# Performance work log

Hardware: AMD Instinct MI355X
Metric: run time of the kernel (lower is better)

## Reference

```python
import jax
import jax.numpy as jnp
from jax import lax

D_MODEL = 2048
BATCH = 2
SEQ = 4096
DEPTH = 2
DEC_BATCH = 4
DEC_SEQ = 2048

GRID_W = 64
PLE_DIM = 256
D_FF = 4 * D_MODEL
ROPE_THETA = 10000.0
EPS = 1e-6

MLA_HEADS = 8
MLA_NOPE = 128
MLA_ROPE = 64
MLA_QK = MLA_NOPE + MLA_ROPE
MLA_V = 128
Q_LORA = 512
KV_LORA = 256
MLA_QBLOCK = 128

NA_HEADS = 8
NA_HEAD_DIM = 128
NA_KH_MAX = 8
NA_KW = 16

SWA_HEADS = 16
SWA_KV_HEADS = 4
SWA_HEAD_DIM = 128
SWA_WINDOW = 128
SWA_BLOCK = 128

EVEN_IN = Q_LORA + KV_LORA + MLA_ROPE + 3 * NA_HEADS * NA_HEAD_DIM
EVEN_MIX = MLA_HEADS * MLA_V + NA_HEADS * NA_HEAD_DIM
ODD_IN = (SWA_HEADS + 2 * SWA_KV_HEADS) * SWA_HEAD_DIM
ODD_MIX = SWA_HEADS * SWA_HEAD_DIM
N_EVEN = (DEPTH + 1) // 2
N_ODD = DEPTH // 2


def rms_norm(x, g):
    xf = x.astype(jnp.float32)
    y = xf * lax.rsqrt(jnp.mean(xf * xf, axis=-1, keepdims=True) + EPS)
    return (y * g.astype(jnp.float32)).astype(x.dtype)


def rope_tables(T, dim):
    inv_freq = 1.0 / (ROPE_THETA ** (jnp.arange(0, dim, 2, dtype=jnp.float32) / dim))
    ang = jnp.arange(T, dtype=jnp.float32)[:, None] * inv_freq[None, :]
    return jnp.cos(ang), jnp.sin(ang)


def apply_rope(x, cos, sin):
    half = x.shape[-1] // 2
    x1, x2 = x[..., :half], x[..., half:]
    c = cos[:, None, :].astype(x.dtype)
    s = sin[:, None, :].astype(x.dtype)
    return jnp.concatenate([x1 * c - x2 * s, x2 * c + x1 * s], axis=-1)


def mla_attention(q_lat, kv_lat, k_rope, q_a_norm, w_q_b, kv_a_norm, w_kv_b,
                  q_nope_norm, q_rope_norm, k_nope_norm, k_rope_norm):
    B, T, _ = q_lat.shape
    q = (rms_norm(q_lat, q_a_norm) @ w_q_b).reshape(B, T, MLA_HEADS, MLA_QK)
    kv = (rms_norm(kv_lat, kv_a_norm) @ w_kv_b).reshape(B, T, MLA_HEADS, MLA_NOPE + MLA_V)
    cos, sin = rope_tables(T, MLA_ROPE)
    q_nope = rms_norm(q[..., :MLA_NOPE], q_nope_norm)
    q_rope = apply_rope(rms_norm(q[..., MLA_NOPE:], q_rope_norm), cos, sin)
    k_nope = rms_norm(kv[..., :MLA_NOPE], k_nope_norm)
    v = kv[..., MLA_NOPE:]
    k_r = apply_rope(rms_norm(k_rope, k_rope_norm)[:, :, None, :], cos, sin)[:, :, 0, :]
    scale = MLA_QK ** -0.5
    nb = T // MLA_QBLOCK
    qn_blocks = q_nope.reshape(B, nb, MLA_QBLOCK, MLA_HEADS, MLA_NOPE).transpose(1, 0, 2, 3, 4)
    qr_blocks = q_rope.reshape(B, nb, MLA_QBLOCK, MLA_HEADS, MLA_ROPE).transpose(1, 0, 2, 3, 4)

    def attend_block(blk):
        qn, qr = blk
        s = jnp.einsum('bqhd,bkhd->bhqk', qn, k_nope) + jnp.einsum('bqhd,bkd->bhqk', qr, k_r)
        p = jax.nn.softmax(s.astype(jnp.float32) * scale, axis=-1).astype(v.dtype)
        return jnp.einsum('bhqk,bkhd->bqhd', p, v)

    o = lax.map(attend_block, (qn_blocks, qr_blocks))
    return o.transpose(1, 0, 2, 3, 4).reshape(B, T, MLA_HEADS * MLA_V)


def neighbourhood_attention(q, k, v, rpb):
    B, T, H, dh = q.shape
    rows = T // GRID_W
    kh = min(NA_KH_MAX, rows)
    col = jnp.arange(GRID_W)
    c_start = jnp.clip(col - NA_KW // 2, 0, GRID_W - NA_KW)
    kcol = c_start[:, None] + jnp.arange(NA_KW)[None, :]
    dc_idx = kcol - col[:, None] + (NA_KW - 1)
    scale = dh ** -0.5
    q_rows = q.reshape(B, rows, GRID_W, H, dh).transpose(1, 0, 2, 3, 4)

    def row_block(args):
        r, q_row = args
        r_start = jnp.clip(r - kh // 2, 0, rows - kh)
        krow = r_start + jnp.arange(kh)
        idx = krow[None, :, None] * GRID_W + kcol[:, None, :]
        kg = k[:, idx]
        vg = v[:, idx]
        dr_idx = krow - r + (NA_KH_MAX - 1)
        bias = rpb[:, dr_idx[None, :, None], dc_idx[:, None, :]]
        s = jnp.einsum('bwhd,bwijhd->bhwij', q_row, kg).astype(jnp.float32) * scale
        s = s + bias[None].astype(jnp.float32)
        p = jax.nn.softmax(s.reshape(B, H, GRID_W, kh * NA_KW), axis=-1)
        p = p.reshape(B, H, GRID_W, kh, NA_KW).astype(v.dtype)
        return jnp.einsum('bhwij,bwijhd->bwhd', p, vg)

    o = lax.map(row_block, (jnp.arange(rows), q_rows))
    return o.transpose(1, 0, 2, 3, 4).reshape(B, T, H * dh)


def sliding_window_attention(q, k, v, sinks):
    B, T, H, dh = q.shape
    hkv = k.shape[2]
    G = H // hkv
    nb = T // SWA_BLOCK
    qb = q.reshape(B, nb, SWA_BLOCK, hkv, G, dh)
    pad = ((0, 0), (SWA_BLOCK, SWA_BLOCK), (0, 0), (0, 0))
    kp = jnp.pad(k, pad).reshape(B, nb + 2, SWA_BLOCK, hkv, dh)
    vp = jnp.pad(v, pad).reshape(B, nb + 2, SWA_BLOCK, hkv, dh)
    kw = jnp.concatenate([kp[:, :-2], kp[:, 1:-1], kp[:, 2:]], axis=2)
    vw = jnp.concatenate([vp[:, :-2], vp[:, 1:-1], vp[:, 2:]], axis=2)
    qpos = jnp.arange(T).reshape(nb, SWA_BLOCK)
    kpos = (jnp.arange(nb)[:, None] - 1) * SWA_BLOCK + jnp.arange(3 * SWA_BLOCK)[None, :]
    mask = ((jnp.abs(qpos[:, :, None] - kpos[:, None, :]) <= SWA_WINDOW)
            & (kpos[:, None, :] >= 0) & (kpos[:, None, :] < T))
    scale = dh ** -0.5
    s = jnp.einsum('bnqkgd,bnskd->bnkgqs', qb, kw).astype(jnp.float32) * scale
    s = jnp.where(mask[None, :, None, None], s, -jnp.inf)
    sink = jnp.broadcast_to(sinks.astype(jnp.float32).reshape(hkv, G)[None, None, :, :, None, None],
                            s.shape[:-1] + (1,))
    p = jax.nn.softmax(jnp.concatenate([s, sink], axis=-1), axis=-1)[..., :-1]
    o = jnp.einsum('bnkgqs,bnskd->bnqkgd', p.astype(v.dtype), vw)
    return o.reshape(B, T, H * dh)


def even_mixer(h, w_in, q_a_norm, w_q_b, kv_a_norm, w_kv_b, q_nope_norm, q_rope_norm,
               k_nope_norm, k_rope_norm, na_q_norm, na_k_norm, na_rpb, w_out):
    B, T, _ = h.shape
    z = h @ w_in
    o1 = Q_LORA
    o2 = o1 + KV_LORA
    o3 = o2 + MLA_ROPE
    na_w = NA_HEADS * NA_HEAD_DIM
    o4 = o3 + na_w
    o5 = o4 + na_w
    mla_out = mla_attention(z[..., :o1], z[..., o1:o2], z[..., o2:o3], q_a_norm, w_q_b,
                            kv_a_norm, w_kv_b, q_nope_norm, q_rope_norm, k_nope_norm, k_rope_norm)
    nq = rms_norm(z[..., o3:o4].reshape(B, T, NA_HEADS, NA_HEAD_DIM), na_q_norm)
    nk = rms_norm(z[..., o4:o5].reshape(B, T, NA_HEADS, NA_HEAD_DIM), na_k_norm)
    nv = z[..., o5:].reshape(B, T, NA_HEADS, NA_HEAD_DIM)
    na_out = neighbourhood_attention(nq, nk, nv, na_rpb)
    return jnp.concatenate([mla_out, na_out], axis=-1) @ w_out


def odd_mixer(h, w_in, q_norm, k_norm, sinks, w_out):
    B, T, _ = h.shape
    z = h @ w_in
    nq = SWA_HEADS * SWA_HEAD_DIM
    nkv = SWA_KV_HEADS * SWA_HEAD_DIM
    q = rms_norm(z[..., :nq].reshape(B, T, SWA_HEADS, SWA_HEAD_DIM), q_norm)
    k = rms_norm(z[..., nq:nq + nkv].reshape(B, T, SWA_KV_HEADS, SWA_HEAD_DIM), k_norm)
    v = z[..., nq + nkv:].reshape(B, T, SWA_KV_HEADS, SWA_HEAD_DIM)
    cos, sin = rope_tables(T, SWA_HEAD_DIM)
    q = apply_rope(q, cos, sin)
    k = apply_rope(k, cos, sin)
    return sliding_window_attention(q, k, v, sinks) @ w_out


def squared_relu_mlp(h, w_up, w_down):
    a = jax.nn.relu(h @ w_up)
    return (a * a) @ w_down


def per_layer_embedding(x, p_i, w_gate, w_proj, g):
    return jax.nn.sigmoid(x @ w_gate) * rms_norm(p_i @ w_proj, g)


def setup_inputs(seed: int = 0) -> dict:
    key = jax.random.key(seed)
    ks = list(jax.random.split(key, 40))

    def nrm(shape, scale):
        return jax.random.normal(ks.pop(), shape, jnp.float32) * scale

    def gain(shape):
        return 1.0 + 0.1 * jax.random.normal(ks.pop(), shape, jnp.float32)

    D = D_MODEL
    return {
        'x_prompt': nrm((BATCH, SEQ, D), 1.0),
        'x_sample': nrm((DEC_BATCH, DEC_SEQ, D), 1.0),
        'p_prompt': nrm((DEPTH, BATCH, SEQ, PLE_DIM), 1.0),
        'p_sample': nrm((DEPTH, DEC_BATCH, DEC_SEQ, PLE_DIM), 1.0),
        'attn_norm': gain((DEPTH, D)),
        'mlp_norm': gain((DEPTH, D)),
        'w_up': nrm((DEPTH, D, D_FF), D ** -0.5),
        'w_down': nrm((DEPTH, D_FF, D), D_FF ** -0.5),
        'ple_gate': nrm((DEPTH, D, D), D ** -0.5),
        'ple_proj': nrm((DEPTH, PLE_DIM, D), PLE_DIM ** -0.5),
        'ple_norm': gain((DEPTH, D)),
        'ev_w_in': nrm((N_EVEN, D, EVEN_IN), D ** -0.5),
        'mla_q_a_norm': gain((N_EVEN, Q_LORA)),
        'mla_w_q_b': nrm((N_EVEN, Q_LORA, MLA_HEADS * MLA_QK), Q_LORA ** -0.5),
        'mla_kv_a_norm': gain((N_EVEN, KV_LORA)),
        'mla_w_kv_b': nrm((N_EVEN, KV_LORA, MLA_HEADS * (MLA_NOPE + MLA_V)), KV_LORA ** -0.5),
        'mla_q_nope_norm': gain((N_EVEN, MLA_NOPE)),
        'mla_q_rope_norm': gain((N_EVEN, MLA_ROPE)),
        'mla_k_nope_norm': gain((N_EVEN, MLA_NOPE)),
        'mla_k_rope_norm': gain((N_EVEN, MLA_ROPE)),
        'na_q_norm': gain((N_EVEN, NA_HEAD_DIM)),
        'na_k_norm': gain((N_EVEN, NA_HEAD_DIM)),
        'na_rpb': nrm((N_EVEN, NA_HEADS, 2 * NA_KH_MAX - 1, 2 * NA_KW - 1), 0.5),
        'ev_w_out': nrm((N_EVEN, EVEN_MIX, D), EVEN_MIX ** -0.5),
        'od_w_in': nrm((N_ODD, D, ODD_IN), D ** -0.5),
        'swa_q_norm': gain((N_ODD, SWA_HEAD_DIM)),
        'swa_k_norm': gain((N_ODD, SWA_HEAD_DIM)),
        'swa_sinks': nrm((N_ODD, SWA_HEADS), 1.0),
        'od_w_out': nrm((N_ODD, ODD_MIX, D), ODD_MIX ** -0.5),
    }


def reference(x_prompt, x_sample, p_prompt, p_sample, attn_norm, mlp_norm, w_up, w_down,
              ple_gate, ple_proj, ple_norm, ev_w_in, mla_q_a_norm, mla_w_q_b, mla_kv_a_norm,
              mla_w_kv_b, mla_q_nope_norm, mla_q_rope_norm, mla_k_nope_norm, mla_k_rope_norm,
              na_q_norm, na_k_norm, na_rpb, ev_w_out, od_w_in, swa_q_norm, swa_k_norm,
              swa_sinks, od_w_out):
    def run(x, p):
        for i in range(DEPTH):
            j = i // 2
            h = rms_norm(x, attn_norm[i])
            if i % 2 == 0:
                mix = even_mixer(h, ev_w_in[j], mla_q_a_norm[j], mla_w_q_b[j], mla_kv_a_norm[j],
                                 mla_w_kv_b[j], mla_q_nope_norm[j], mla_q_rope_norm[j],
                                 mla_k_nope_norm[j], mla_k_rope_norm[j], na_q_norm[j],
                                 na_k_norm[j], na_rpb[j], ev_w_out[j])
            else:
                mix = odd_mixer(h, od_w_in[j], swa_q_norm[j], swa_k_norm[j], swa_sinks[j],
                                od_w_out[j])
            x = x + mix
            x = x + squared_relu_mlp(rms_norm(x, mlp_norm[i]), w_up[i], w_down[i])
            x = x + per_layer_embedding(x, p[i], ple_gate[i], ple_proj[i], ple_norm[i])
        return x

    y_prompt = run(x_prompt, p_prompt)
    y_sample = run(x_sample, p_sample)
    return (y_prompt, y_sample)
```

## Files before the change

kernel.hip:

```cpp
#include <hip/hip_runtime.h>
#include <hip/hip_cooperative_groups.h>
#include <cstdio>
namespace cg = cooperative_groups;

#define LAS __attribute__((address_space(3)))
typedef unsigned short bf16_t;
typedef short bf16x8 __attribute__((ext_vector_type(8)));
typedef float f32x4 __attribute__((ext_vector_type(4)));
typedef float f32x16 __attribute__((ext_vector_type(16)));
typedef unsigned u32x4 __attribute__((ext_vector_type(4)));
typedef unsigned u32x2 __attribute__((ext_vector_type(2)));
typedef short s16x4 __attribute__((ext_vector_type(4)));

constexpr int M = 16384, D = 2048, DFF = 8192;
constexpr int EV_IN = 3904, EV_INP = 4096, OD_IN = 3072;
constexpr float EPS = 1e-6f;
constexpr float LOG2E = 1.4426950408889634f;
constexpr int NTHREADS = 512, NWAVES = 8;
constexpr int LDS_BYTES = 136 * 1024;
#ifndef ONLY
#define ONLY 0xffffffff
#endif
#define PH(b) (((ONLY) >> (b)) & 1u)
#ifndef REP_CONV
#define REP_CONV 1
#endif
#ifndef REP_ATT
#define REP_ATT 1
#endif
#define REP_MLA 1
#define REP_NA 1
#define REP_SWA 1
#ifndef REP_PREP
#define REP_PREP 1
#endif

enum { I_XP = 0, I_XS, I_PP, I_PS, I_ATTN_NORM, I_MLP_NORM, I_WUP, I_WDOWN, I_PLE_GATE, I_PLE_PROJ, I_PLE_NORM, I_EV_WIN, I_QA_NORM, I_WQB, I_KVA_NORM,
       I_WKVB, I_QNOPE_NORM, I_QROPE_NORM, I_KNOPE_NORM, I_KROPE_NORM, I_NAQ_NORM, I_NAK_NORM, I_RPB, I_EV_WOUT, I_OD_WIN, I_SWAQ_NORM, I_SWAK_NORM, I_SINKS, I_OD_WOUT, N_IN };

struct Params { const float* in[N_IN]; float* out; unsigned char* ws; };
typedef const Params __attribute__((address_space(4)))* KP;
#define KARG(name) KP name = (KP)__builtin_amdgcn_kernarg_segment_ptr(); asm volatile("" : "+s"(name))

constexpr size_t MiB = 1024 * 1024;
constexpr size_t W_UP = 0, W_DOWN = 32 * MiB, W_GATE = 64 * MiB, W_PROJ = 72 * MiB, W_MIX = 73 * MiB;
constexpr size_t W_EVIN = W_MIX, W_QB = W_MIX + 16 * MiB, W_KVB = W_QB + 3 * MiB / 2, W_EVOUT = W_KVB + 1 * MiB;
constexpr size_t W_ODIN = W_MIX, W_ODOUT = W_MIX + 12 * MiB;
constexpr size_t WS_H = 100 * MiB, WS_E = 164 * MiB, WS_PB = 228 * MiB, WS_BIG = 236 * MiB, WS_MISC = 492 * MiB;
constexpr size_t WS_BAR = WS_MISC + 512 * 1024;
constexpr size_t WS_SS = WS_MISC;
constexpr size_t WS_ROPE64 = WS_MISC + 1 * MiB, WS_ROPE128 = WS_MISC + 2 * MiB, W_GATE1 = WS_MISC + 4 * MiB, WS_PB1 = WS_MISC + 12 * MiB, WS_END = WS_MISC + 20 * MiB;
constexpr size_t B_H2 = WS_BIG + 192 * MiB;
constexpr size_t B_Z = WS_BIG;
constexpr size_t B_Q1 = WS_BIG, B_KV1 = WS_BIG + 48 * MiB;
constexpr size_t B_NQ = WS_BIG + 128 * MiB, B_NK = WS_BIG + 160 * MiB, B_NVT = WS_BIG + 192 * MiB;
constexpr size_t B_QN = WS_BIG + 224 * MiB, B_KVN = WS_BIG + 240 * MiB, B_KR = WS_BIG + 248 * MiB;
constexpr size_t B_OCAT0 = WS_BIG;
constexpr size_t HE_QM = WS_H, HE_KM = WS_H + 48 * MiB, HE_VTM = WS_H + 96 * MiB;
constexpr size_t B_SQ = WS_BIG + 96 * MiB, B_SK = WS_BIG + 160 * MiB, B_SVT = WS_BIG + 176 * MiB, B_OCAT1 = WS_BIG + 192 * MiB;
constexpr size_t B_ACT = WS_BIG;

__device__ __forceinline__ unsigned cvt_pk_bf16(float lo, float hi) { unsigned r; asm volatile("v_cvt_pk_bf16_f32 %0, %1, %2" : "=v"(r) : "v"(lo), "v"(hi)); return r; }
__device__ __forceinline__ float bf2f(unsigned short b) { return __uint_as_float(((unsigned)b) << 16); }
__device__ __forceinline__ float bflo(unsigned w) { return __uint_as_float(w << 16); }
__device__ __forceinline__ float bfhi(unsigned w) { return __uint_as_float(w & 0xffff0000u); }
__device__ __forceinline__ unsigned short f2bf(float f) { return (unsigned short)(cvt_pk_bf16(f, 0.f) & 0xffffu); }
__device__ __forceinline__ float wave_sum(float v) {
#pragma unroll
    for (int o = 1; o < 64; o <<= 1) v += __shfl_xor(v, o);
    return v;
}
template <int W> __device__ __forceinline__ float group_sum(float v) {
#pragma unroll
    for (int o = 1; o < W; o <<= 1) v += __shfl_xor(v, o);
    return v;
}
__device__ __forceinline__ unsigned dpp_ror8(unsigned x) { return (unsigned)__builtin_amdgcn_update_dpp(0, (int)x, 0x128, 0xf, 0xf, false); }
__device__ __forceinline__ int tok_pos(int tok) { return tok < 8192 ? (tok & 4095) : (tok & 2047); }


#define XB_TMO      128
#define XB_XCNT(j)  (256  + 64 * (j))
#define XB_XSUB(j)  (1280 + 64 * (j))
#define XB_XGEN(j)  (2304 + 64 * (j))
#define XB_TOP      3328
#define XB_TOPGEN   3392
#define XCD_BAR_WORDS 3456
#define XB_SPIN_CAP (1u << 18)
__device__ __forceinline__ unsigned xb_ld(unsigned* p)              { return __hip_atomic_load(p, __ATOMIC_RELAXED, __HIP_MEMORY_SCOPE_AGENT); }
__device__ __forceinline__ unsigned xb_add(unsigned* p, unsigned v) { return __hip_atomic_fetch_add(p, v, __ATOMIC_RELAXED, __HIP_MEMORY_SCOPE_AGENT); }
__device__ __forceinline__ unsigned xb_xcc_id() { return (unsigned)__builtin_amdgcn_s_getreg((3 << 11) | 20) & 0xFu; }
#define XB_SPIN(cond, bar) do { unsigned _sp = 0; while (cond) { __builtin_amdgcn_s_sleep(1); \
    if ((++_sp & 255u) == 0u) { if (xb_ld(&(bar)[XB_TMO])) break; if (_sp > XB_SPIN_CAP) { atomicAdd(&(bar)[XB_TMO], 1u); break; } } } } while (0)
struct XcdBarrier { unsigned* bar; unsigned x; volatile LAS unsigned* st; };
__device__ __forceinline__ XcdBarrier xcd_barrier_post(unsigned* bar, volatile LAS unsigned* st) {
    XcdBarrier b; b.bar = bar; b.x = xb_xcc_id(); b.st = st;
    if (threadIdx.x == 0) (void)xb_add(&bar[XB_XCNT(b.x)], 1u);
    return b;
}
__device__ __forceinline__ void xcd_barrier_complete(unsigned* bar, unsigned x, unsigned& nloc, unsigned& nx) {
    const unsigned G = gridDim.x * gridDim.y * gridDim.z;
    unsigned sum, cnt, mine, sp = 0u;
    for (;;) {
        sum = 0u; cnt = 0u; mine = 0u;
#pragma unroll
        for (unsigned j = 0; j < 16; ++j) { const unsigned c = xb_ld(&bar[XB_XCNT(j)]); sum += c; cnt += (c > 0u) ? 1u : 0u; mine = (j == x) ? c : mine; }
        if (sum == G) break;
        __builtin_amdgcn_s_sleep(1);
        if ((++sp & 255u) == 0u) { if (xb_ld(&bar[XB_TMO])) break; if (sp > XB_SPIN_CAP) { atomicAdd(&bar[XB_TMO], 1u); break; } }
    }
// ... 18 lines not shown
            else XB_SPIN(xb_ld(&bar[XB_TOPGEN]) == tg, bar);
            __builtin_amdgcn_fence(__ATOMIC_ACQUIRE, "agent");
            xb_add(&bar[XB_XGEN(b.x)], 1u);
            asm volatile("s_waitcnt vmcnt(0)" ::: "memory");
        } else {
            XB_SPIN(xb_ld(&bar[XB_XGEN(b.x)]) == gen, bar);
            __builtin_amdgcn_fence(__ATOMIC_ACQUIRE, "agent");
            asm volatile("s_waitcnt vmcnt(0)" ::: "memory");
        }
    }
    __syncthreads();
}

namespace pg8 {
constexpr int BM = 256, BK = 64, HALF = 128, HTB = HALF * BK * 2, STAGE_BYTES = 8 * HTB, NXCD = 8, WGM = 8;
__device__ __forceinline__ int lds_byte(int r, int c) { const int st = (r >> 4) * 2 + (c >> 5), rr = r & 15, cc = c & 31, ob = rr * 64 + cc * 2; return st * 1024 + (ob ^ (((ob >> 9) & 1) << 5)); }
__device__ __forceinline__ void stage_rc(int b, int& R, int& C) { const int st = b / 1024, sb = b % 1024, swz = sb ^ (((sb >> 9) & 1) << 5); R = (st >> 1) * 16 + swz / 64; C = (st & 1) * 32 + (swz % 64) / 2; }
__device__ __forceinline__ int perm32(int rho) { const int n = rho >> 4, i = rho & 15; return 8 * (i >> 2) + 4 * n + (i & 3); }

struct Unit { int pm, pn; };
struct Gemm { const bf16_t* A; const bf16_t* Bt; int M, N, K; };
struct StaticOrder {
    int nM, nN, nwg, G, c, ioff, icnt;
    __device__ void init(int M_, int N_, int G_, int c_, int ioff_ = 0, int icnt_ = 1 << 20) { nM = M_ / BM; nN = N_ / BM; nwg = nM * nN; G = G_; c = c_; ioff = ioff_; icnt = icnt_; }
    __device__ bool next(int i, Unit& u) const {
        if (i >= icnt) return false;
        const long L = (long)(i + ioff) * G + c; if (L >= nwg) return false;
        int wgid = (int)L; { const int q = nwg / NXCD, r = nwg % NXCD, xcd = wgid % NXCD, off = wgid / NXCD; wgid = (xcd < r ? xcd * (q + 1) : r * (q + 1) + (xcd - r) * q) + off; }
        const int nig = WGM * nN, gid = wgid / nig, fm = gid * WGM, gsz = (nM - fm) < WGM ? (nM - fm) : WGM;
        u.pm = fm + ((wgid % nig) % gsz); u.pn = (wgid % nig) / gsz; return true;
    }
};

__device__ __forceinline__ void store_pair_lines(bf16_t* O, int ldc, int row, int fr, int col0, u32x4 wA, u32x4 wB) {
    const u32x4 sA = {dpp_ror8(wA.x), dpp_ror8(wA.y), dpp_ror8(wA.z), dpp_ror8(wA.w)}, sB = {dpp_ror8(wB.x), dpp_ror8(wB.y), dpp_ror8(wB.z), dpp_ror8(wB.w)};
    const bool lo = fr < 8;
    const u32x4 o1 = lo ? wA : sB, o2 = lo ? sA : wB;
    const int r1 = row - fr + (fr & 7), cb = col0 + (lo ? 0 : 8);
    *(u32x4*)(O + (size_t)r1 * ldc + cb) = o1;
    *(u32x4*)(O + (size_t)(r1 + 8) * ldc + cb) = o2;
}
__device__ __forceinline__ void load_pair_lines(const bf16_t* P, int ld, int row, int fr, int col0, u32x4& wA, u32x4& wB, int boff = 8) {
    const bool lo = fr < 8;
    const int r1 = row - fr + (fr & 7), cb = col0 + (lo ? 0 : boff);
    const u32x4 l1 = *(const u32x4*)(P + (size_t)r1 * ld + cb), l2 = *(const u32x4*)(P + (size_t)(r1 + 8) * ld + cb);
    const u32x4 s1 = {dpp_ror8(l1.x), dpp_ror8(l1.y), dpp_ror8(l1.z), dpp_ror8(l1.w)}, s2 = {dpp_ror8(l2.x), dpp_ror8(l2.y), dpp_ror8(l2.z), dpp_ror8(l2.w)};
    wA = lo ? l1 : s2; wB = lo ? s1 : l2;
}
template <int ACT  > struct EpiBf16 {
    static constexpr bool PERM = true, F32OUT = false;
    bf16_t* O; int ldc;
    const float* ssin;
    float* ssout;
    __device__ __forceinline__ void operator()(const f32x4 (&acc)[2][2][4][2], const Unit& u, int wr, int wc, int fr, int fq) const {
        const int row0 = u.pm * BM + wr * 64 + fr; const int col0 = u.pn * BM + wc * 64 + 16 * fq;
#pragma unroll
        for (int ai = 0; ai < 2; ++ai)
#pragma unroll
            for (int m = 0; m < 4; ++m) { const int row = row0 + ai * HALF + m * 16;
                const float rs = ssin ? __builtin_amdgcn_rsqf(ssin[row] * (1.f / D) + EPS) : 1.0f; float sq = 0.f; u32x4 w[2];
#pragma unroll
                for (int bj = 0; bj < 2; ++bj) { f32x4 v0 = acc[ai][bj][m][0] * rs, v1 = acc[ai][bj][m][1] * rs;
                    if (ACT == 1) {
#pragma unroll
                        for (int j = 0; j < 4; ++j) { const float a = fmaxf(v0[j], 0.f), b = fmaxf(v1[j], 0.f); v0[j] = a * a; v1[j] = b * b; } }
                    sq += (v0[0] * v0[0] + v0[1] * v0[1]) + (v0[2] * v0[2] + v0[3] * v0[3]) + (v1[0] * v1[0] + v1[1] * v1[1]) + (v1[2] * v1[2] + v1[3] * v1[3]);
// ... 219 lines not shown
        for (int a = 0; a < 2; ++a)
#pragma unroll
            for (int b = 0; b < 2; ++b)
#pragma unroll
                for (int m = 0; m < 4; ++m)
#pragma unroll
                    for (int n = 0; n < 2; ++n) acc[a][b][m][n] = (f32x4){0.f, 0.f, 0.f, 0.f};
        cur = nxt; cA = nA; cB = nB; ++ui;
    }
    PG8_WAIT_V(0);
    if (wr == 0) PG8_BAR;
    PG8_BAR;
#undef PG8_SA
#undef PG8_SB
#undef PG8_STAGE
#undef PG8_LDA
#undef PG8_LDB
#undef PG8_MMA
#undef PG8_WAIT_V
#undef PG8_WAIT_L
#undef PG8_BAR
#undef PG8_SCHED
}
template <class Epi>
__device__ __forceinline__ void run_gemm(LAS unsigned char* lds, const bf16_t* A, const bf16_t* Bt, int N, int K, const Epi& E, int ioff = 0, int icnt = 1 << 20) {
    Gemm g{A, Bt, M, N, K}; StaticOrder S; S.init(M, N, (int)gridDim.x, (int)blockIdx.x, ioff, icnt);
    gemm_phase<Epi>(lds, g, S, E);
    __syncthreads();
}
}

__device__ __forceinline__ void transpose_item(const float* W, int K, int N, bf16_t* WT, LAS float* scr, int item, int lane, const float* gk) {
    const int nblk = N / 64, kb = item / nblk, nb = item % nblk, k0 = 64 * kb, n0 = 64 * nb;
    LAS unsigned char* tb = (LAS unsigned char*)scr;
    f32x4 v[16];
#pragma unroll
    for (int i = 0; i < 16; ++i) { const int kk = 4 * i + (lane >> 4); v[i] = *(const f32x4*)(W + (size_t)(k0 + kk) * N + n0 + 4 * (lane & 15)); }
    if (gk) {
#pragma unroll
        for (int i = 0; i < 16; ++i) v[i] *= gk[k0 + 4 * i + (lane >> 4)]; }
#pragma unroll
    for (int i = 0; i < 16; ++i) { u32x2 w; w.x = cvt_pk_bf16(v[i][0], v[i][1]); w.y = cvt_pk_bf16(v[i][2], v[i][3]);
        *(LAS u32x2*)(tb + (4 * i + (lane >> 4)) * 144 + 8 * (lane & 15)) = w; }
    asm volatile("s_waitcnt lgkmcnt(0)" ::: "memory");
    const int g = lane >> 4, i16 = lane & 15;
    const int rd_off = (i16 >> 2) * 144 + 8 * (i16 & 3);
#pragma unroll
    for (int nbk = 0; nbk < 4; ++nbk) {
        const LAS unsigned char* a1 = tb + (8 * g) * 144 + 32 * nbk + rd_off;
        const s16x4 qa1 = __builtin_amdgcn_ds_read_tr16_b64_v4i16((LAS s16x4*)a1), qa2 = __builtin_amdgcn_ds_read_tr16_b64_v4i16((LAS s16x4*)(a1 + 4 * 144));
        const s16x4 qb1 = __builtin_amdgcn_ds_read_tr16_b64_v4i16((LAS s16x4*)(a1 + 32 * 144)), qb2 = __builtin_amdgcn_ds_read_tr16_b64_v4i16((LAS s16x4*)(a1 + 36 * 144));
        const bf16x8 pa = {qa1[0], qa1[1], qa1[2], qa1[3], qa2[0], qa2[1], qa2[2], qa2[3]}, pb = {qb1[0], qb1[1], qb1[2], qb1[3], qb2[0], qb2[1], qb2[2], qb2[3]};
        const u32x4 wA = *(const u32x4*)&pa, wB = *(const u32x4*)&pb;
        const u32x4 sA = {dpp_ror8(wA.x), dpp_ror8(wA.y), dpp_ror8(wA.z), dpp_ror8(wA.w)}, sB = {dpp_ror8(wB.x), dpp_ror8(wB.y), dpp_ror8(wB.z), dpp_ror8(wB.w)};
        const bool lo = i16 < 8;
        const u32x4 o1 = lo ? wA : sB, o2 = lo ? sA : wB;
        bf16_t* dst = WT + (size_t)(n0 + 16 * nbk + (i16 & 7)) * K + k0 + 8 * (g + (lo ? 0 : 4));
        *(u32x4*)dst = o1; *(u32x4*)(dst + (size_t)8 * K) = o2; }
    asm volatile("s_waitcnt lgkmcnt(0)" ::: "memory");
}
__device__ __forceinline__ void convert_matrix(const float* W, int K, int N, bf16_t* WT, LAS float* scr, int gw, int ngw, int lane, const float* gk = nullptr) {
    const int nitems = (K / 64) * (N / 64);
    for (int it = gw; it < nitems; it += ngw) transpose_item(W, K, N, WT, scr, it, lane, gk);
}

__device__ __forceinline__ void norm_row(const float* xrow, const float* g, bf16_t* orow, float* xcopy, int lane) {
    f32x4 v[8]; float s = 0.f;
#pragma unroll
    for (int j = 0; j < 4; ++j) { v[2 * j] = ((const f32x4*)xrow)[2 * (lane + 64 * j)]; v[2 * j + 1] = ((const f32x4*)xrow)[2 * (lane + 64 * j) + 1]; }
#pragma unroll
    for (int j = 0; j < 8; ++j) s += (v[j][0] * v[j][0] + v[j][1] * v[j][1]) + (v[j][2] * v[j][2] + v[j][3] * v[j][3]);
    if (xcopy) {
#pragma unroll
        for (int j = 0; j < 4; ++j) { ((f32x4*)xcopy)[2 * (lane + 64 * j)] = v[2 * j]; ((f32x4*)xcopy)[2 * (lane + 64 * j) + 1] = v[2 * j + 1]; } }
    const float rinv = 1.0f / sqrtf(wave_sum(s) * (1.f / D) + EPS);
#pragma unroll
    for (int j = 0; j < 4; ++j) { const f32x4 g0 = ((const f32x4*)g)[2 * (lane + 64 * j)], g1 = ((const f32x4*)g)[2 * (lane + 64 * j) + 1]; const f32x4 a = v[2 * j], c = v[2 * j + 1];
        u32x4 w; w.x = cvt_pk_bf16(a[0] * rinv * g0[0], a[1] * rinv * g0[1]); w.y = cvt_pk_bf16(a[2] * rinv * g0[2], a[3] * rinv * g0[3]);
        w.z = cvt_pk_bf16(c[0] * rinv * g1[0], c[1] * rinv * g1[1]); w.w = cvt_pk_bf16(c[2] * rinv * g1[2], c[3] * rinv * g1[3]);
        ((u32x4*)orow)[lane + 64 * j] = w; }
}
__device__ __forceinline__ float rinv_row_bf16(const bf16_t* erow, int lane) {
    float s = 0.f;
#pragma unroll
    for (int j = 0; j < 4; ++j) { const u32x4 w = ((const u32x4*)erow)[lane + 64 * j];
        const float a0 = bflo(w.x), a1 = bfhi(w.x), a2 = bflo(w.y), a3 = bfhi(w.y), a4 = bflo(w.z), a5 = bfhi(w.z), a6 = bflo(w.w), a7 = bfhi(w.w);
        s += (a0 * a0 + a1 * a1) + (a2 * a2 + a3 * a3) + (a4 * a4 + a5 * a5) + (a6 * a6 + a7 * a7); }
    return 1.0f / sqrtf(wave_sum(s) * (1.f / D) + EPS);
}
__device__ __forceinline__ void conv_p_row(const float* prow, bf16_t* orow, int lane) {
    const f32x4 v = ((const f32x4*)prow)[lane]; u32x2 w; w.x = cvt_pk_bf16(v[0], v[1]); w.y = cvt_pk_bf16(v[2], v[3]); ((u32x2*)orow)[lane] = w;
// ... 146 lines not shown
#pragma unroll
        for (int t = 0; t < 2; ++t) {
            const unsigned x0 = cvt_pk_bf16(O[db][8 * t + 0] * inv, O[db][8 * t + 1] * inv), x1 = cvt_pk_bf16(O[db][8 * t + 2] * inv, O[db][8 * t + 3] * inv);
            const unsigned y0 = cvt_pk_bf16(O[db][8 * t + 4] * inv, O[db][8 * t + 5] * inv), y1 = cvt_pk_bf16(O[db][8 * t + 6] * inv, O[db][8 * t + 7] * inv);
            auto r0 = __builtin_amdgcn_permlane32_swap(x0, y0, false, false); auto r1 = __builtin_amdgcn_permlane32_swap(x1, y1, false, false);
            u32x4 w = {r0[0], r1[0], r0[1], r1[1]};
            *(u32x4*)(optr + db * 32 + 16 * t + 8 * hh) = w;
        }
    __syncthreads();
}

__global__ void __launch_bounds__(NTHREADS, 2) fwd_megakernel(Params P) {
    extern __shared__ __attribute__((aligned(16))) unsigned char lds_raw[];
    LAS unsigned char* lds = (LAS unsigned char*)lds_raw;
    cg::grid_group grid = cg::this_grid();
    if (threadIdx.x < 4) ((LAS unsigned*)(lds + LDS_BYTES - 16))[threadIdx.x] = 0u;
    __syncthreads();
    XcdBarrier xbar;
    { KARG(kpb); xbar = xcd_barrier_post((unsigned*)(kpb->ws + WS_BAR), (volatile LAS unsigned*)(lds + LDS_BYTES - 16)); }
#define GRID_SYNC() xcd_barrier(xbar)
    { KARG(kpc); if (kpc->ws == nullptr) grid.sync(); }
#define PHASE_VARS \
    KARG(kp); unsigned char* ws = kp->ws; float* X = kp->out; \
    int tid = threadIdx.x; asm volatile("" : "+v"(tid)); const int lane = tid & 63, wave = __builtin_amdgcn_readfirstlane(tid >> 6); \
    int bid = blockIdx.x; asm volatile("" : "+s"(bid)); const int G = gridDim.x; const int gw = bid * NWAVES + wave, ngw = G * NWAVES; \
    bf16_t* H = (bf16_t*)(ws + WS_H); bf16_t* E = (bf16_t*)(ws + WS_E); bf16_t* PB = (bf16_t*)(ws + WS_PB); \
    float* SS = (float*)(ws + WS_SS); float* ROPE64 = (float*)(ws + WS_ROPE64); float* ROPE128 = (float*)(ws + WS_ROPE128); \
    LAS float* scr = (LAS float*)(lds + wave * 16640); \
    (void)X; (void)H; (void)E; (void)PB; (void)SS; (void)ROPE64; (void)ROPE128; (void)scr; (void)gw; (void)ngw; (void)lane; (void)G

    if (PH(0)) {
        PHASE_VARS;
        _Pragma("unroll 1") for (int rep_ = 0; rep_ < REP_CONV; ++rep_) {
        convert_matrix(kp->in[I_WUP], D, DFF, (bf16_t*)(ws + W_UP), scr, gw, ngw, lane, kp->in[I_MLP_NORM]);
        convert_matrix(kp->in[I_WDOWN], DFF, D, (bf16_t*)(ws + W_DOWN), scr, gw, ngw, lane);
        convert_matrix(kp->in[I_PLE_GATE], D, D, (bf16_t*)(ws + W_GATE), scr, gw, ngw, lane);
        convert_matrix(kp->in[I_PLE_PROJ], 256, D, (bf16_t*)(ws + W_PROJ), scr, gw, ngw, lane);
        convert_matrix(kp->in[I_EV_WIN], D, EV_IN, (bf16_t*)(ws + W_EVIN), scr, gw, ngw, lane);
        convert_matrix(kp->in[I_WQB], 512, 1536, (bf16_t*)(ws + W_QB), scr, gw, ngw, lane);
        convert_matrix(kp->in[I_WKVB], 256, 2048, (bf16_t*)(ws + W_KVB), scr, gw, ngw, lane);
        convert_matrix(kp->in[I_EV_WOUT], D, D, (bf16_t*)(ws + W_EVOUT), scr, gw, ngw, lane);
        }
        for (int i = bid * NTHREADS + tid; i < 4096 * 32; i += G * NTHREADS) { const int pos = i >> 5, f = i & 31;
            const float inv = exp2f(-(float)(2 * f) / 64.0f * 13.287712379549449f);
            double rev = (double)pos * (double)inv * 0.15915494309189535; rev -= floor(rev);
            ROPE64[i] = __builtin_amdgcn_cosf((float)rev); ROPE64[4096 * 32 + i] = __builtin_amdgcn_sinf((float)rev); }
        for (int i = bid * NTHREADS + tid; i < 4096 * 64; i += G * NTHREADS) { const int pos = i >> 6, f = i & 63;
            const float inv = exp2f(-(float)(2 * f) / 128.0f * 13.287712379549449f);
            double rev = (double)pos * (double)inv * 0.15915494309189535; rev -= floor(rev);
            ROPE128[i] = __builtin_amdgcn_cosf((float)rev); ROPE128[4096 * 64 + i] = __builtin_amdgcn_sinf((float)rev); }
        _Pragma("unroll 1") for (int rp_ = 0; rp_ < REP_PREP; ++rp_) for (int row = gw; row < M; row += ngw) {
            const float* xr = row < 8192 ? kp->in[I_XP] + (size_t)row * D : kp->in[I_XS] + (size_t)(row - 8192) * D;
            norm_row(xr, kp->in[I_ATTN_NORM], H + (size_t)row * D, nullptr, lane);
            const float* pr = row < 8192 ? kp->in[I_PP] + (size_t)row * 256 : kp->in[I_PS] + (size_t)(row - 8192) * 256;
            conv_p_row(pr, PB + (size_t)row * 256, lane);
            conv_p_row(pr + (size_t)8192 * 256, (bf16_t*)(ws + WS_PB1) + (size_t)row * 256, lane);
        }
        for (int i = bid * NTHREADS + tid; i < 5 * M; i += G * NTHREADS) SS[i] = 0.f;
    }
    GRID_SYNC();

    if (PH(1)) { PHASE_VARS; pg8::EpiBf16<0> Ep{(bf16_t*)(ws + B_Z), EV_INP, nullptr, nullptr}; pg8::run_gemm(lds, H, (const bf16_t*)(ws + W_EVIN), EV_INP, D, Ep); }
    GRID_SYNC();

    if (PH(2)) {
        PHASE_VARS;
        const bf16_t* Z = (const bf16_t*)(ws + B_Z);
        bf16_t* QN = (bf16_t*)(ws + B_QN); bf16_t* KVN = (bf16_t*)(ws + B_KVN); bf16_t* KR = (bf16_t*)(ws + B_KR);
        bf16_t* NQ = (bf16_t*)(ws + B_NQ); bf16_t* NK = (bf16_t*)(ws + B_NK); bf16_t* NVT = (bf16_t*)(ws + B_NVT);
// ... 77 lines not shown
            { float v[8] = {bflo(qr.x), bfhi(qr.x), bflo(qr.y), bfhi(qr.y), bflo(qr.z), bfhi(qr.z), bflo(qr.w), bfhi(qr.w)};
              const float cc[8] = {c0[0], c0[1], c0[2], c0[3], c1[0], c1[1], c1[2], c1[3]}, sn[8] = {s0[0], s0[1], s0[2], s0[3], s1[0], s1[1], s1[2], s1[3]};
              float ss = 0.f;
#pragma unroll
              for (int j = 0; j < 8; ++j) ss += v[j] * v[j];
              const float ri = 1.0f / sqrtf(group_sum<8>(ss) * (1.f / 64.f) + EPS);
              float o[8];
#pragma unroll
              for (int j = 0; j < 8; ++j) { const float y = v[j] * ri * gqr[j]; const float yp = __shfl_xor(y, 4); o[j] = (sl < 4 ? y * cc[j] - yp * sn[j] : y * cc[j] + yp * sn[j]) * CM; }
              u32x4 w; w.x = cvt_pk_bf16(o[0], o[1]); w.y = cvt_pk_bf16(o[2], o[3]); w.z = cvt_pk_bf16(o[4], o[5]); w.w = cvt_pk_bf16(o[6], o[7]);
              *(u32x4*)(qo + 128 + sl * 8) = w; }
            { float v[16] = {bflo(ka.x), bfhi(ka.x), bflo(ka.y), bfhi(ka.y), bflo(ka.z), bfhi(ka.z), bflo(ka.w), bfhi(ka.w), bflo(kb.x), bfhi(kb.x), bflo(kb.y), bfhi(kb.y), bflo(kb.z), bfhi(kb.z), bflo(kb.w), bfhi(kb.w)};
              float ss = 0.f;
#pragma unroll
              for (int j = 0; j < 16; ++j) ss += v[j] * v[j];
              const float ri = 1.0f / sqrtf(group_sum<8>(ss) * (1.f / 128.f) + EPS);
              u32x4 o0, o1;
              o0.x = cvt_pk_bf16(v[0] * ri * gkn[0], v[1] * ri * gkn[1]); o0.y = cvt_pk_bf16(v[2] * ri * gkn[2], v[3] * ri * gkn[3]); o0.z = cvt_pk_bf16(v[4] * ri * gkn[4], v[5] * ri * gkn[5]); o0.w = cvt_pk_bf16(v[6] * ri * gkn[6], v[7] * ri * gkn[7]);
              o1.x = cvt_pk_bf16(v[8] * ri * gkn[8], v[9] * ri * gkn[9]); o1.y = cvt_pk_bf16(v[10] * ri * gkn[10], v[11] * ri * gkn[11]); o1.z = cvt_pk_bf16(v[12] * ri * gkn[12], v[13] * ri * gkn[13]); o1.w = cvt_pk_bf16(v[14] * ri * gkn[14], v[15] * ri * gkn[15]);
              *(u32x4*)(ko + sl * 16) = o0; *(u32x4*)(ko + sl * 16 + 8) = o1; }
            *(u32x4*)(ko + 128 + sl * 8) = krv;
        }
        __syncthreads();
        _Pragma("unroll 1") for (int rp_ = 0; rp_ < REP_PREP; ++rp_) for (int it = bid; it < 256 * 8; it += G) { const int tt = it >> 3, h = it & 7;
            vt_item(lds, KV1 + (size_t)(tt * 64) * 2048 + h * 256 + 128, 2048, VTM + (size_t)(h * 128) * M, tt * 64); }
    }
    GRID_SYNC();

    if (PH(5)) {
        PHASE_VARS;
        const bf16_t* QM = (const bf16_t*)(ws + HE_QM); const bf16_t* KM = (const bf16_t*)(ws + HE_KM); const bf16_t* VTM = (const bf16_t*)(ws + HE_VTM);
        const bf16_t* NQ = (const bf16_t*)(ws + B_NQ); const bf16_t* NK = (const bf16_t*)(ws + B_NK); const bf16_t* NVT = (const bf16_t*)(ws + B_NVT);
        bf16_t* OC = (bf16_t*)(ws + B_OCAT0);
        _Pragma("unroll 1") for (int rep_ = 0; rep_ < REP_MLA; ++rep_)
        for (int u = bid; u < 512; u += G) {
            int seqbase, T, h, qb;
            int uu = u; if (G == 256) { const int b = u & 255, x = b & 7, j = b >> 3; uu = (u < 256) ? (x * 2 + (j >> 4)) * 16 + (j & 15) : 256 + (x * 4 + (j >> 3)) * 8 + (j & 7); }
            if (uu < 256) { const int s = uu >> 7; seqbase = s * 4096; T = 4096; h = (uu >> 4) & 7; qb = uu & 15; }
            else { const int v = uu - 256; const int s = v >> 6; seqbase = 8192 + s * 2048; T = 2048; h = (v >> 3) & 7; qb = v & 7; }
            const int tq = seqbase + qb * 256 + wave * 32 + (lane & 31);
            const int t0 = seqbase >> 6, t1 = (seqbase + T) >> 6;
            attn_unit<192, 0>(lds, QM + (size_t)tq * 1536 + h * 192, KM + h * 192, 1536, VTM + (size_t)(h * 128) * M, t0, t1, t0, t1, 0, 0, -1e30f, 0.f, OC + (size_t)tq * 2048 + h * 128);
        }
        _Pragma("unroll 1") for (int rep_ = 0; rep_ < REP_NA; ++rep_)
        for (int u = bid; u < 512; u += G) {
            int seqbase, rows, h, rg;
            int uu = u; if (G == 256) { const int b = u & 255, x = b & 7, j = b >> 3; uu = (u < 256) ? (x * 2 + (j >> 4)) * 16 + (j & 15) : 256 + (x * 4 + (j >> 3)) * 8 + (j & 7); }
            if (uu < 256) { const int s = uu >> 7; seqbase = s * 4096; rows = 64; h = (uu >> 4) & 7; rg = uu & 15; }
            else { const int v = uu - 256; const int s = v >> 6; seqbase = 8192 + s * 2048; rows = 32; h = (v >> 3) & 7; rg = v & 7; }
            { LAS float* rpbL = (LAS float*)(lds + AG<128>::RPB_OFF); for (int i = tid; i < 465; i += NTHREADS) rpbL[i] = kp->in[I_RPB][h * 465 + i] * LOG2E; }
            const int r = rg * 4 + (wave >> 1), c = (wave & 1) * 32 + (lane & 31);
            const int tq = seqbase + r * 64 + c;
            const int st0 = seqbase >> 6;
            int rs_lo = rg * 4 - 4; rs_lo = rs_lo < 0 ? 0 : (rs_lo > rows - 8 ? rows - 8 : rs_lo);
            int rs_hi = rg * 4 + 3 - 4; rs_hi = rs_hi < 0 ? 0 : (rs_hi > rows - 8 ? rows - 8 : rs_hi);
            int rs = r - 4; rs = rs < 0 ? 0 : (rs > rows - 8 ? rows - 8 : rs);
            attn_unit<128, 1>(lds, NQ + (size_t)tq * 1024 + h * 128, NK + h * 128, 1024, NVT + (size_t)(h * 128) * M, st0 + rs_lo, st0 + rs_hi + 8, st0 + rs, st0 + rs + 8, c, 7 - r - st0, -1e30f, 0.f,
                              OC + (size_t)tq * 2048 + 1024 + h * 128);
        }
    }
    GRID_SYNC();

    if (PH(6)) { PHASE_VARS; pg8::EpiResidB Ep{nullptr, kp->in[I_XP], kp->in[I_XS], H, SS + 0 * M, nullptr}; pg8::run_gemm(lds, (const bf16_t*)(ws + B_OCAT0), (const bf16_t*)(ws + W_EVOUT), D, D, Ep); }
    if (PH(6)) { PHASE_VARS; pg8::EpiBf16<0> Ep{E, D, nullptr, SS + 3 * M}; pg8::run_gemm(lds, PB, (const bf16_t*)(ws + W_PROJ), D, 256, Ep); }
    GRID_SYNC();

    if (PH(9)) { PHASE_VARS; pg8::EpiBf16<1> Ep{(bf16_t*)(ws + B_ACT), DFF, nullptr, nullptr};
        const int ksp = (G == 256) ? ((bid >> 3) & 7) : (1 << 20);
        pg8::run_gemm(lds, H, (const bf16_t*)(ws + W_UP), DFF, D, Ep, 0, ksp);
        convert_matrix(kp->in[I_OD_WIN], D, OD_IN, (bf16_t*)(ws + W_ODIN), scr, gw, ngw, lane, kp->in[I_ATTN_NORM] + D);
        convert_matrix(kp->in[I_OD_WOUT], D, D, (bf16_t*)(ws + W_ODOUT), scr, gw, ngw, lane);
        convert_matrix(kp->in[I_PLE_GATE] + (size_t)D * D, D, D, (bf16_t*)(ws + W_GATE1), scr, gw, ngw, lane);
        convert_matrix(kp->in[I_PLE_PROJ] + (size_t)256 * D, 256, D, (bf16_t*)(ws + W_PROJ), scr, gw, ngw, lane);
        __syncthreads();
        pg8::run_gemm(lds, H, (const bf16_t*)(ws + W_UP), DFF, D, Ep, ksp, 1 << 20); }
    GRID_SYNC();
    if (PH(10)) { PHASE_VARS; pg8::EpiResidB Ep{H, nullptr, nullptr, (bf16_t*)X, nullptr, SS + 0 * M};
        const int ksp = (G == 256) ? ((bid >> 3) % 3) : (1 << 20);
        pg8::run_gemm(lds, (const bf16_t*)(ws + B_ACT), (const bf16_t*)(ws + W_DOWN), D, DFF, Ep, 0, ksp);
        convert_matrix(kp->in[I_WUP] + (size_t)D * DFF, D, DFF, (bf16_t*)(ws + W_UP), scr, gw, ngw, lane, kp->in[I_MLP_NORM] + D);
        __syncthreads();
        pg8::run_gemm(lds, (const bf16_t*)(ws + B_ACT), (const bf16_t*)(ws + W_DOWN), D, DFF, Ep, ksp, 1 << 20); }
    GRID_SYNC();
    if (PH(11)) { PHASE_VARS; pg8::EpiGateB Ep{(const bf16_t*)X, E, SS + 3 * M, kp->in[I_PLE_NORM], H, SS + 2 * M, nullptr};
        const int ksp = (G == 256) ? ((bid >> 3) % 3) : (1 << 20);
        pg8::run_gemm(lds, (const bf16_t*)X, (const bf16_t*)(ws + W_GATE), D, D, Ep, 0, ksp);
        convert_matrix(kp->in[I_WDOWN] + (size_t)D * DFF, DFF, D, (bf16_t*)(ws + W_DOWN), scr, gw, ngw, lane);
        __syncthreads();
        pg8::run_gemm(lds, (const bf16_t*)X, (const bf16_t*)(ws + W_GATE), D, D, Ep, ksp, 1 << 20); }
    GRID_SYNC();

    if (PH(7)) {
// ... 94 lines not shown
```

Measured before the change: 3.856 ms.

## Move MLP and gate weight conversion into attention phase, staggered across blocks

Conversion of the up, down and PLE-gate weights moves out of the initial conversion phase and into the attention phase. Each block does the conversion between attention units at a slot chosen from its block index, so the memory-bound conversion overlaps with compute-bound attention in other blocks. The transpose helper is also rewritten to stage fp32 values in padded LDS and convert on read, replacing the ds_read_tr16 plus DPP shuffle path. The risk is load imbalance in the attention phase, and the new transpose path may be slower per item.

```diff
diff --git a/kernel.hip b/kernel.hip
--- a/kernel.hip
+++ b/kernel.hip
@@ -10,7 +10,6 @@
 typedef float f32x16 __attribute__((ext_vector_type(16)));
 typedef unsigned u32x4 __attribute__((ext_vector_type(4)));
 typedef unsigned u32x2 __attribute__((ext_vector_type(2)));
-typedef short s16x4 __attribute__((ext_vector_type(4)));
 
 constexpr int M = 16384, D = 2048, DFF = 8192;
 constexpr int EV_IN = 3904, EV_INP = 4096, OD_IN = 3072;
@@ -75,7 +74,6 @@
     for (int o = 1; o < W; o <<= 1) v += __shfl_xor(v, o);
     return v;
 }
-__device__ __forceinline__ unsigned dpp_ror8(unsigned x) { return (unsigned)__builtin_amdgcn_update_dpp(0, (int)x, 0x128, 0xf, 0xf, false); }
 __device__ __forceinline__ int tok_pos(int tok) { return tok < 8192 ? (tok & 4095) : (tok & 2047); }
 
 
@@ -160,6 +158,7 @@
     }
 };
 
+__device__ __forceinline__ unsigned dpp_ror8(unsigned x) { return (unsigned)__builtin_amdgcn_update_dpp(0, (int)x, 0x128, 0xf, 0xf, false); }
 __device__ __forceinline__ void store_pair_lines(bf16_t* O, int ldc, int row, int fr, int col0, u32x4 wA, u32x4 wB) {
     const u32x4 sA = {dpp_ror8(wA.x), dpp_ror8(wA.y), dpp_ror8(wA.z), dpp_ror8(wA.w)}, sB = {dpp_ror8(wB.x), dpp_ror8(wB.y), dpp_ror8(wB.z), dpp_ror8(wB.w)};
     const bool lo = fr < 8;
@@ -445,7 +444,6 @@
 
 __device__ __forceinline__ void transpose_item(const float* W, int K, int N, bf16_t* WT, LAS float* scr, int item, int lane, const float* gk) {
     const int nblk = N / 64, kb = item / nblk, nb = item % nblk, k0 = 64 * kb, n0 = 64 * nb;
-    LAS unsigned char* tb = (LAS unsigned char*)scr;
     f32x4 v[16];
 #pragma unroll
     for (int i = 0; i < 16; ++i) { const int kk = 4 * i + (lane >> 4); v[i] = *(const f32x4*)(W + (size_t)(k0 + kk) * N + n0 + 4 * (lane & 15)); }
@@ -453,23 +451,13 @@
 #pragma unroll
         for (int i = 0; i < 16; ++i) v[i] *= gk[k0 + 4 * i + (lane >> 4)]; }
 #pragma unroll
-    for (int i = 0; i < 16; ++i) { u32x2 w; w.x = cvt_pk_bf16(v[i][0], v[i][1]); w.y = cvt_pk_bf16(v[i][2], v[i][3]);
-        *(LAS u32x2*)(tb + (4 * i + (lane >> 4)) * 144 + 8 * (lane & 15)) = w; }
+    for (int i = 0; i < 16; ++i) { LAS float* d = scr + (4 * i + (lane >> 4)) * 65 + 4 * (lane & 15); d[0] = v[i][0]; d[1] = v[i][1]; d[2] = v[i][2]; d[3] = v[i][3]; }
     asm volatile("s_waitcnt lgkmcnt(0)" ::: "memory");
-    const int g = lane >> 4, i16 = lane & 15;
-    const int rd_off = (i16 >> 2) * 144 + 8 * (i16 & 3);
-#pragma unroll
-    for (int nbk = 0; nbk < 4; ++nbk) {
-        const LAS unsigned char* a1 = tb + (8 * g) * 144 + 32 * nbk + rd_off;
-        const s16x4 qa1 = __builtin_amdgcn_ds_read_tr16_b64_v4i16((LAS s16x4*)a1), qa2 = __builtin_amdgcn_ds_read_tr16_b64_v4i16((LAS s16x4*)(a1 + 4 * 144));
-        const s16x4 qb1 = __builtin_amdgcn_ds_read_tr16_b64_v4i16((LAS s16x4*)(a1 + 32 * 144)), qb2 = __builtin_amdgcn_ds_read_tr16_b64_v4i16((LAS s16x4*)(a1 + 36 * 144));
-        const bf16x8 pa = {qa1[0], qa1[1], qa1[2], qa1[3], qa2[0], qa2[1], qa2[2], qa2[3]}, pb = {qb1[0], qb1[1], qb1[2], qb1[3], qb2[0], qb2[1], qb2[2], qb2[3]};
-        const u32x4 wA = *(const u32x4*)&pa, wB = *(const u32x4*)&pb;
-        const u32x4 sA = {dpp_ror8(wA.x), dpp_ror8(wA.y), dpp_ror8(wA.z), dpp_ror8(wA.w)}, sB = {dpp_ror8(wB.x), dpp_ror8(wB.y), dpp_ror8(wB.z), dpp_ror8(wB.w)};
-        const bool lo = i16 < 8;
-        const u32x4 o1 = lo ? wA : sB, o2 = lo ? sA : wB;
-        bf16_t* dst = WT + (size_t)(n0 + 16 * nbk + (i16 & 7)) * K + k0 + 8 * (g + (lo ? 0 : 4));
-        *(u32x4*)dst = o1; *(u32x4*)(dst + (size_t)8 * K) = o2; }
+    const int c = lane & 7;
+#pragma unroll
+    for (int j = 0; j < 8; ++j) { const int n = (lane >> 3) + 8 * j; const LAS float* s = scr + (8 * c) * 65 + n;
+        u32x4 o; o.x = cvt_pk_bf16(s[0 * 65], s[1 * 65]); o.y = cvt_pk_bf16(s[2 * 65], s[3 * 65]); o.z = cvt_pk_bf16(s[4 * 65], s[5 * 65]); o.w = cvt_pk_bf16(s[6 * 65], s[7 * 65]);
+        *(u32x4*)(WT + (size_t)(n0 + n) * K + k0 + 8 * c) = o; }
     asm volatile("s_waitcnt lgkmcnt(0)" ::: "memory");
 }
 __device__ __forceinline__ void convert_matrix(const float* W, int K, int N, bf16_t* WT, LAS float* scr, int gw, int ngw, int lane, const float* gk = nullptr) {
@@ -682,9 +670,6 @@
     if (PH(0)) {
         PHASE_VARS;
         _Pragma("unroll 1") for (int rep_ = 0; rep_ < REP_CONV; ++rep_) {
-        convert_matrix(kp->in[I_WUP], D, DFF, (bf16_t*)(ws + W_UP), scr, gw, ngw, lane, kp->in[I_MLP_NORM]);
-        convert_matrix(kp->in[I_WDOWN], DFF, D, (bf16_t*)(ws + W_DOWN), scr, gw, ngw, lane);
-        convert_matrix(kp->in[I_PLE_GATE], D, D, (bf16_t*)(ws + W_GATE), scr, gw, ngw, lane);
         convert_matrix(kp->in[I_PLE_PROJ], 256, D, (bf16_t*)(ws + W_PROJ), scr, gw, ngw, lane);
         convert_matrix(kp->in[I_EV_WIN], D, EV_IN, (bf16_t*)(ws + W_EVIN), scr, gw, ngw, lane);
         convert_matrix(kp->in[I_WQB], 512, 1536, (bf16_t*)(ws + W_QB), scr, gw, ngw, lane);
@@ -828,8 +813,15 @@
         const bf16_t* QM = (const bf16_t*)(ws + HE_QM); const bf16_t* KM = (const bf16_t*)(ws + HE_KM); const bf16_t* VTM = (const bf16_t*)(ws + HE_VTM);
         const bf16_t* NQ = (const bf16_t*)(ws + B_NQ); const bf16_t* NK = (const bf16_t*)(ws + B_NK); const bf16_t* NVT = (const bf16_t*)(ws + B_NVT);
         bf16_t* OC = (bf16_t*)(ws + B_OCAT0);
+        const int cslot = (G == 256) ? ((bid >> 3) % 5) : 0; int aunit = 0;
+#define A1_CONV() do { if (aunit == cslot) { __syncthreads(); \
+            convert_matrix(kp->in[I_WUP], D, DFF, (bf16_t*)(ws + W_UP), scr, gw, ngw, lane, kp->in[I_MLP_NORM]); \
+            convert_matrix(kp->in[I_WDOWN], DFF, D, (bf16_t*)(ws + W_DOWN), scr, gw, ngw, lane); \
+            convert_matrix(kp->in[I_PLE_GATE], D, D, (bf16_t*)(ws + W_GATE), scr, gw, ngw, lane); \
+            __syncthreads(); } ++aunit; } while (0)
         _Pragma("unroll 1") for (int rep_ = 0; rep_ < REP_MLA; ++rep_)
         for (int u = bid; u < 512; u += G) {
+            A1_CONV();
             int seqbase, T, h, qb;
             int uu = u; if (G == 256) { const int b = u & 255, x = b & 7, j = b >> 3; uu = (u < 256) ? (x * 2 + (j >> 4)) * 16 + (j & 15) : 256 + (x * 4 + (j >> 3)) * 8 + (j & 7); }
             if (uu < 256) { const int s = uu >> 7; seqbase = s * 4096; T = 4096; h = (uu >> 4) & 7; qb = uu & 15; }
@@ -840,6 +832,7 @@
         }
         _Pragma("unroll 1") for (int rep_ = 0; rep_ < REP_NA; ++rep_)
         for (int u = bid; u < 512; u += G) {
+            A1_CONV();
             int seqbase, rows, h, rg;
             int uu = u; if (G == 256) { const int b = u & 255, x = b & 7, j = b >> 3; uu = (u < 256) ? (x * 2 + (j >> 4)) * 16 + (j & 15) : 256 + (x * 4 + (j >> 3)) * 8 + (j & 7); }
             if (uu < 256) { const int s = uu >> 7; seqbase = s * 4096; rows = 64; h = (uu >> 4) & 7; rg = uu & 15; }
@@ -854,6 +847,8 @@
             attn_unit<128, 1>(lds, NQ + (size_t)tq * 1024 + h * 128, NK + h * 128, 1024, NVT + (size_t)(h * 128) * M, st0 + rs_lo, st0 + rs_hi + 8, st0 + rs, st0 + rs + 8, c, 7 - r - st0, -1e30f, 0.f,
                               OC + (size_t)tq * 2048 + 1024 + h * 128);
         }
+        if (aunit <= cslot) { aunit = cslot; A1_CONV(); }
+#undef A1_CONV
     }
     GRID_SYNC();
 
```

New measurement: 3.793 ms. No clear change (-1.6%).
